# Kernel optimization log

Hardware: AMD Instinct MI355X
Metric: run time of the kernel (lower is better)

Reference implementation:

```python
"""Hybrid bidirectional encoder trunk: 4 interleaved layers (MLA, chunked gMLP, MLA, chunked gMLP), applied with one shared parameter set to two request batches.

Inputs:
  x_prompt (BATCH, SEQ, D_MODEL), x_sample (DEC_BATCH, DEC_SEQ, D_MODEL), plus per-layer weights stacked per mixer type.
Outputs:
  (y_prompt (BATCH, SEQ, D_MODEL), y_sample (DEC_BATCH, DEC_SEQ, D_MODEL)).

Each layer: x + W_out( mixer(RMSNorm(x)) * silu(gate) ), where the mixer input and the SiLU gate come from one combined input projection.
Layer i uses mixer (i mod 2): 0 = multi-head latent attention (low-rank q / kv, decoupled shared rotary key, bidirectional),
1 = chunked gMLP spatial gating (u * (W_s v + b) over 128-position chunks, one full 128x128 W_s per channel group).
A final RMSNorm is applied after the last layer.
"""
import jax, jax.numpy as jnp
from jax import lax

D_MODEL = 1024
BATCH = 8
SEQ = 4096
DEPTH = 4
DEC_BATCH = 2
DEC_SEQ = 8192

N_MIXERS = 2
N_A_LAYERS = (DEPTH + 1) // 2
N_B_LAYERS = DEPTH // 2

A_HEADS = 8
A_Q_LORA = 384
A_KV_LORA = 256
A_NOPE = 128
A_ROPE = 64
A_V = 128
A_WIDTH = A_HEADS * A_V
A_IN = A_Q_LORA + A_KV_LORA + A_ROPE + A_WIDTH
ROPE_THETA = 10000.0
Q_BLOCK = 128

B_WIDTH = 2 * D_MODEL
B_GROUPS = 8
B_GROUP_DIM = B_WIDTH // B_GROUPS
B_CHUNK = 128
B_IN = 3 * B_WIDTH

RMS_EPS = 1e-6
LN_EPS = 1e-5


def rmsnorm(x, g):
    x32 = x.astype(jnp.float32)
    y = x32 * lax.rsqrt(jnp.mean(x32 * x32, axis=-1, keepdims=True) + RMS_EPS)
    return y.astype(x.dtype) * g


def layernorm(x, g, b):
    x32 = x.astype(jnp.float32)
    mu = jnp.mean(x32, axis=-1, keepdims=True)
    xc = x32 - mu
    y = xc * lax.rsqrt(jnp.mean(xc * xc, axis=-1, keepdims=True) + LN_EPS)
    return y.astype(x.dtype) * g + b


def rope_tables(seq, dtype):
    inv = ROPE_THETA ** (-jnp.arange(0, A_ROPE, 2, dtype=jnp.float32) / A_ROPE)
    ang = jnp.arange(seq, dtype=jnp.float32)[:, None] * inv[None, :]
    ang = jnp.concatenate([ang, ang], axis=-1)
    return jnp.cos(ang).astype(dtype), jnp.sin(ang).astype(dtype)


def apply_rope(x, cos, sin):
    half = A_ROPE // 2
    x1, x2 = x[..., :half], x[..., half:]
    rot = jnp.concatenate([-x2, x1], axis=-1)
    return x * cos + rot * sin


def mla_attention(q_nope, q_rope, k_nope, k_rope, v):
    bsz, seq = q_nope.shape[0], q_nope.shape[1]
    nb = seq // Q_BLOCK
    scale = (A_NOPE + A_ROPE) ** -0.5

    def blocks(t):
        return jnp.moveaxis(t.reshape(bsz, nb, Q_BLOCK, *t.shape[2:]), 1, 0)

    def one_block(qb):
        qn, qr = qb
        s = (jnp.einsum('bqhd,bkhd->bhqk', qn, k_nope)
             + jnp.einsum('bqhr,bkr->bhqk', qr, k_rope))
        p = jax.nn.softmax(s.astype(jnp.float32) * scale, axis=-1).astype(v.dtype)
        return jnp.einsum('bhqk,bkhd->bqhd', p, v)

    o = lax.map(one_block, (blocks(q_nope), blocks(q_rope)))
    return jnp.moveaxis(o, 0, 1).reshape(bsz, seq, A_WIDTH)


def mla_layer(x, g, w_in, q_norm, kv_norm, w_q_up, w_kv_up, w_out):
    bsz, seq, _ = x.shape
    h = rmsnorm(x, g)
    proj = h @ w_in
    q_lat, kv_lat, k_rope, gate = jnp.split(
        proj, [A_Q_LORA, A_Q_LORA + A_KV_LORA, A_Q_LORA + A_KV_LORA + A_ROPE], axis=-1)
    q = (rmsnorm(q_lat, q_norm) @ w_q_up).reshape(bsz, seq, A_HEADS, A_NOPE + A_ROPE)
    kv = (rmsnorm(kv_lat, kv_norm) @ w_kv_up).reshape(bsz, seq, A_HEADS, A_NOPE + A_V)
    q_nope, q_rope = q[..., :A_NOPE], q[..., A_NOPE:]
    k_nope, v = kv[..., :A_NOPE], kv[..., A_NOPE:]
    cos, sin = rope_tables(seq, x.dtype)
    q_rope = apply_rope(q_rope, cos[:, None, :], sin[:, None, :])
    k_rope = apply_rope(k_rope, cos, sin)
    o = mla_attention(q_nope, q_rope, k_nope, k_rope, v)
    return x + (o * jax.nn.silu(gate)) @ w_out


def gmlp_layer(x, g, w_in, ln_g, ln_b, w_s, b_s, w_out):
    bsz, seq, _ = x.shape
    nc = seq // B_CHUNK
    h = rmsnorm(x, g)
    u, v, gate = jnp.split(h @ w_in, 3, axis=-1)
    u = jax.nn.gelu(u, approximate=False)
    v = layernorm(jax.nn.gelu(v, approximate=False), ln_g, ln_b)
    vc = v.reshape(bsz, nc, B_CHUNK, B_GROUPS, B_GROUP_DIM)
    sv = jnp.einsum('gpq,bnqgd->bnpgd', w_s, vc) + jnp.transpose(b_s)[:, :, None]
    s = u * sv.reshape(bsz, seq, B_WIDTH)
    return x + (s * jax.nn.silu(gate)) @ w_out


def trunk(x, norm_g, final_g,
          a_w_in, a_q_norm, a_kv_norm, a_w_q_up, a_w_kv_up, a_w_out,
          b_w_in, b_ln_g, b_ln_b, b_w_s, b_b_s, b_w_out):
    for i in range(DEPTH):
        j = i // N_MIXERS
        if i % N_MIXERS == 0:
            x = mla_layer(x, norm_g[i], a_w_in[j], a_q_norm[j], a_kv_norm[j],
                          a_w_q_up[j], a_w_kv_up[j], a_w_out[j])
        else:
            x = gmlp_layer(x, norm_g[i], b_w_in[j], b_ln_g[j], b_ln_b[j],
                           b_w_s[j], b_b_s[j], b_w_out[j])
    return rmsnorm(x, final_g)


def setup_inputs(seed: int = 0) -> dict:
    key = jax.random.key(seed)
    ks = jax.random.split(key, 20)
    f32 = jnp.float32

    def nrm(k, shape, scale):
        return jax.random.normal(k, shape, f32) * scale

    return {
        "x_prompt": nrm(ks[0], (BATCH, SEQ, D_MODEL), 1.0),
        "x_sample": nrm(ks[1], (DEC_BATCH, DEC_SEQ, D_MODEL), 1.0),
        "norm_g": 1.0 + nrm(ks[2], (DEPTH, D_MODEL), 0.02),
        "final_g": 1.0 + nrm(ks[3], (D_MODEL,), 0.02),
        "a_w_in": nrm(ks[4], (N_A_LAYERS, D_MODEL, A_IN), D_MODEL ** -0.5),
        "a_q_norm": 1.0 + nrm(ks[5], (N_A_LAYERS, A_Q_LORA), 0.02),
        "a_kv_norm": 1.0 + nrm(ks[6], (N_A_LAYERS, A_KV_LORA), 0.02),
        "a_w_q_up": nrm(ks[7], (N_A_LAYERS, A_Q_LORA, A_HEADS * (A_NOPE + A_ROPE)), A_Q_LORA ** -0.5),
        "a_w_kv_up": nrm(ks[8], (N_A_LAYERS, A_KV_LORA, A_HEADS * (A_NOPE + A_V)), A_KV_LORA ** -0.5),
        "a_w_out": nrm(ks[9], (N_A_LAYERS, A_WIDTH, D_MODEL), A_WIDTH ** -0.5),
        "b_w_in": nrm(ks[10], (N_B_LAYERS, D_MODEL, B_IN), D_MODEL ** -0.5),
        "b_ln_g": 1.0 + nrm(ks[11], (N_B_LAYERS, B_WIDTH), 0.02),
        "b_ln_b": nrm(ks[12], (N_B_LAYERS, B_WIDTH), 0.02),
        "b_w_s": nrm(ks[13], (N_B_LAYERS, B_GROUPS, B_CHUNK, B_CHUNK), B_CHUNK ** -0.5),
        "b_b_s": 1.0 + nrm(ks[14], (N_B_LAYERS, B_GROUPS, B_CHUNK), 0.02),
        "b_w_out": nrm(ks[15], (N_B_LAYERS, B_WIDTH, D_MODEL), B_WIDTH ** -0.5),
    }


def reference(x_prompt, x_sample, norm_g, final_g,
              a_w_in, a_q_norm, a_kv_norm, a_w_q_up, a_w_kv_up, a_w_out,
              b_w_in, b_ln_g, b_ln_b, b_w_s, b_b_s, b_w_out):
    y_prompt = trunk(x_prompt, norm_g, final_g,
                     a_w_in, a_q_norm, a_kv_norm, a_w_q_up, a_w_kv_up, a_w_out,
                     b_w_in, b_ln_g, b_ln_b, b_w_s, b_b_s, b_w_out)
    y_sample = trunk(x_sample, norm_g, final_g,
                     a_w_in, a_q_norm, a_kv_norm, a_w_q_up, a_w_kv_up, a_w_out,
                     b_w_in, b_ln_g, b_ln_b, b_w_s, b_b_s, b_w_out)
    return (y_prompt, y_sample)
```

## Files before the change

### kernel.hip

```cpp
#include <hip/hip_runtime.h>
#include <hip/hip_cooperative_groups.h>
#include <hip/hip_bf16.h>
#include <cstdio>
#include <cstdint>
namespace cg = cooperative_groups;
namespace pg8 {
#define PG8_LAS __attribute__((address_space(3)))
typedef unsigned short bf16_t;
typedef short bf16x8 __attribute__((ext_vector_type(8)));
typedef float f32x4 __attribute__((ext_vector_type(4)));
typedef unsigned u32x4 __attribute__((ext_vector_type(4)));
constexpr int BM = 256, BK = 64, HALF = 128, HTB = HALF * BK * 2  , STAGE_BYTES = 8 * HTB, NXCD = 8, WGM = 8;

__host__ __device__ __forceinline__ int lds_byte(int r, int c) { const int st = (r >> 4) * 2 + (c >> 5), rr = r & 15, cc = c & 31, ob = rr * 64 + cc * 2; return st * 1024 + (ob ^ (((ob >> 9) & 1) << 5)); }
__host__ __device__ __forceinline__ void stage_rc(int b, int& R, int& C) { const int st = b / 1024, sb = b % 1024, swz = sb ^ (((sb >> 9) & 1) << 5); R = (st >> 1) * 16 + swz / 64; C = (st & 1) * 32 + (swz % 64) / 2; }
__host__ __device__ __forceinline__ int perm32(int rho) { const int n = rho >> 4, i = rho & 15; return 8 * (i >> 2) + 4 * n + (i & 3); }

struct Unit { int pm, pn; };
struct Gemm { const bf16_t* A; const bf16_t* Bt; int M, N, K; };

struct StaticOrder {
    int nM, nN, nwg, G, c;
    __host__ __device__ void init(int M, int N, int G_, int c_) { nM = M / BM; nN = N / BM; nwg = nM * nN; G = G_; c = c_; }
    __host__ __device__ bool next(int i, Unit& u) const {
// ... 331 lines not shown
#undef PG8_LDA
#undef PG8_LDB
#undef PG8_MMA
#undef PG8_WAIT_V
#undef PG8_WAIT_L
#undef PG8_BAR
#undef PG8_SCHED
}
}
namespace att {
using bf16x8 = __attribute__((ext_vector_type(8))) short;
using s16x4  = __attribute__((ext_vector_type(4))) short;
using f32x16 = __attribute__((ext_vector_type(16))) float;
using u32x4  = __attribute__((ext_vector_type(4))) unsigned;
typedef unsigned short bf16_t;
constexpr int NW = 8, QBLK = 32, KVBLK = 64;
constexpr float SCALE = 0.07216878364870322f;
constexpr float THR = 8.f;
constexpr int LDQ = 1536, LDKV = 2048, LDKR = 64, LDG = 1024;
constexpr int SHM_V = KVBLK * 128 * 2, SHM_K = KVBLK * 192 * 2, SHM_ATTN = 3 * SHM_V + 3 * SHM_K + NW * 64 * 4 + NW * 4096;
#define KSWZ(row, colB) ((row) * 384 + ((colB) ^ ((((row) >> 1) & 7) << 4)))
#define SBAR() __builtin_amdgcn_sched_barrier(0)
__device__ __forceinline__ int crow(int r, int hi) { return (r & 3) + 8 * (r >> 2) + 4 * hi; }
__device__ __forceinline__ unsigned cvtpk(float lo, float hi) { unsigned r; asm volatile("v_cvt_pk_bf16_f32 %0, %1, %2" : "=v"(r) : "v"(lo), "v"(hi)); return r; }
__device__ __forceinline__ void partialSM(f32x16& p0, f32x16& p1, float& m_reg, float& mn, float& alpha) {
  constexpr float C = SCALE * 1.4426950408889634f;
  float pmax = p0[0];
#pragma unroll
  for (int r = 1; r < 16; ++r) pmax = fmaxf(pmax, p0[r]);
#pragma unroll
  for (int r = 0; r < 16; ++r) pmax = fmaxf(pmax, p1[r]);
  { auto rr = __builtin_amdgcn_permlane32_swap(__float_as_uint(pmax), __float_as_uint(pmax), false, false);
    pmax = fmaxf(__uint_as_float(rr[0]), __uint_as_float(rr[1])); }
  if (__builtin_expect(__all(pmax - m_reg <= THR / SCALE), 1)) { mn = m_reg; alpha = 1.f; }
  else { mn = fmaxf(m_reg, pmax); alpha = __builtin_amdgcn_exp2f((m_reg - mn) * C); m_reg = mn; }
  float mnC = -mn * C;
#pragma unroll
  for (int r = 0; r < 16; ++r) p0[r] = fmaf(p0[r], C, mnC);
#pragma unroll
  for (int r = 0; r < 16; ++r) p1[r] = fmaf(p1[r], C, mnC);
#pragma unroll
  for (int r = 0; r < 16; ++r) p0[r] = __builtin_amdgcn_exp2f(p0[r]);
}
__device__ __forceinline__ void finishSM(f32x16& p0, f32x16& p1, float alpha, float& l_reg, bf16x8& pa0, bf16x8& pa1, bf16x8& pa2, bf16x8& pa3) {
#pragma unroll
  for (int r = 0; r < 16; ++r) p1[r] = __builtin_amdgcn_exp2f(p1[r]);
  float ps = 0;
#pragma unroll
  for (int r = 0; r < 16; ++r) ps += p0[r];
#pragma unroll
  for (int r = 0; r < 16; ++r) ps += p1[r];
  { auto rr = __builtin_amdgcn_permlane32_swap(__float_as_uint(ps), __float_as_uint(ps), false, false);
    ps = __uint_as_float(rr[0]) + __uint_as_float(rr[1]); }
  l_reg = l_reg * alpha + ps;
#define PK4(P, BASE, OUT) do { unsigned a0 = cvtpk(P[BASE + 0], P[BASE + 1]), a1 = cvtpk(P[BASE + 2], P[BASE + 3]);   \
    unsigned b0 = cvtpk(P[BASE + 4], P[BASE + 5]), b1 = cvtpk(P[BASE + 6], P[BASE + 7]);                              \
    auto r0 = __builtin_amdgcn_permlane32_swap(a0, b0, false, false); auto r1 = __builtin_amdgcn_permlane32_swap(a1, b1, false, false); \
    u32x4 w = {r0[0], r1[0], r0[1], r1[1]}; OUT = *reinterpret_cast<bf16x8*>(&w); } while (0)
  PK4(p0, 0, pa0); PK4(p0, 8, pa1); PK4(p1, 0, pa2); PK4(p1, 8, pa3);
#undef PK4
}
__device__ __forceinline__ void qkt(f32x16& p0, f32x16& p1, const char* Ks, const bf16x8* qr, const char* qrl, int r32, int hi) {
  p0 = f32x16{}; p1 = f32x16{};
#pragma unroll
  for (int d0 = 0; d0 < 8; ++d0) { int cb = (d0 * 16 + hi * 8) * 2;
    bf16x8 b0 = *reinterpret_cast<const bf16x8*>(Ks + KSWZ(r32, cb));
    bf16x8 b1 = *reinterpret_cast<const bf16x8*>(Ks + KSWZ(32 + r32, cb));
    p0 = __builtin_amdgcn_mfma_f32_32x32x16_bf16(b0, qr[d0], p0, 0, 0, 0);
    p1 = __builtin_amdgcn_mfma_f32_32x32x16_bf16(b1, qr[d0], p1, 0, 0, 0); }
#pragma unroll
  for (int d0 = 8; d0 < 12; ++d0) { int cb = (d0 * 16 + hi * 8) * 2;
    bf16x8 b0 = *reinterpret_cast<const bf16x8*>(Ks + KSWZ(r32, cb));
    bf16x8 b1 = *reinterpret_cast<const bf16x8*>(Ks + KSWZ(32 + r32, cb));
    bf16x8 qf = *reinterpret_cast<const bf16x8*>(qrl + (((2 * (d0 - 8) + hi) ^ ((r32 >> 1) & 7)) << 4));
    p0 = __builtin_amdgcn_mfma_f32_32x32x16_bf16(b0, qf, p0, 0, 0, 0);
    p1 = __builtin_amdgcn_mfma_f32_32x32x16_bf16(b1, qf, p1, 0, 0, 0); }
}
__device__ __forceinline__ int v_st(int k, int c) { const int kk = (k & ~0xC) | ((k & 4) << 1) | ((k & 8) >> 1); return ((kk >> 3) * 4 + (c >> 5)) * 512 + ((kk & 7) * 32 + (c & 31)) * 2; }
__device__ __forceinline__ int v_rd_base(int lane) { return ((lane & 3) << 3) | (((lane >> 2) & 3) << 6) | (((lane >> 4) & 1) << 5) | (((lane >> 5) & 1) << 8); }
constexpr int v_rd_off(int d0, int ks, int half) { return d0 * 512 + ks * 4096 + half * 2048; }
template <int OFF> __device__ __forceinline__ s16x4 tr_read(int vb) {
  s16x4 r; asm volatile("ds_read_b64_tr_b16 %0, %1 offset:%2" : "=&v"(r) : "v"(vb), "i"(OFF) : "memory"); return r;
}
template <int KS> __device__ __forceinline__ void pv_ks(f32x16* o, int vb, bf16x8 pa) {
  const s16x4 l0 = tr_read<v_rd_off(0, KS, 0)>(vb), h0 = tr_read<v_rd_off(0, KS, 1)>(vb), l1 = tr_read<v_rd_off(1, KS, 0)>(vb), h1 = tr_read<v_rd_off(1, KS, 1)>(vb);
  const s16x4 l2 = tr_read<v_rd_off(2, KS, 0)>(vb), h2 = tr_read<v_rd_off(2, KS, 1)>(vb), l3 = tr_read<v_rd_off(3, KS, 0)>(vb), h3 = tr_read<v_rd_off(3, KS, 1)>(vb);
  asm volatile("s_waitcnt lgkmcnt(0)" ::: "memory"); SBAR();
#define PK(L, H) (bf16x8){L[0], L[1], L[2], L[3], H[0], H[1], H[2], H[3]}
  o[0] = __builtin_amdgcn_mfma_f32_32x32x16_bf16(pa, PK(l0, h0), o[0], 0, 0, 0);
  o[1] = __builtin_amdgcn_mfma_f32_32x32x16_bf16(pa, PK(l1, h1), o[1], 0, 0, 0);
  o[2] = __builtin_amdgcn_mfma_f32_32x32x16_bf16(pa, PK(l2, h2), o[2], 0, 0, 0);
  o[3] = __builtin_amdgcn_mfma_f32_32x32x16_bf16(pa, PK(l3, h3), o[3], 0, 0, 0);
#undef PK
}
__device__ __forceinline__ void pv_d0(f32x16* o, int vb, bf16x8 pa0, bf16x8 pa1, bf16x8 pa2, bf16x8 pa3) {
  pv_ks<0>(o, vb, pa0); pv_ks<1>(o, vb, pa1); pv_ks<2>(o, vb, pa2); pv_ks<3>(o, vb, pa3);
}
__device__ __forceinline__ void attn_unit(const bf16_t* __restrict__ Qb, const bf16_t* __restrict__ Kn, const bf16_t* __restrict__ Vh, const bf16_t* __restrict__ Kr,
                                          bf16_t* GO, int seq, char* lds, const int tid) {
  const int wid = tid >> 6, lane = tid & 63, r32 = lane & 31, hi = lane >> 5;
  char* V_lds = lds; char* K_lds = lds + 3 * SHM_V;
  float* ws = (float*)(lds + 3 * SHM_V + 3 * SHM_K) + wid * 64; float* li_l = ws; float* al_l = ws + 32;
  if (wid < 4) __builtin_amdgcn_s_setprio(2); else __builtin_amdgcn_s_setprio(0);
  float m_reg = -1e30f, l_reg = 0; f32x16 o[4] = {}; bf16x8 qr[8];
  char* qrl = lds + 3 * SHM_V + 3 * SHM_K + NW * 64 * 4 + wid * 4096 + r32 * 128;
  const bf16_t* Qw = Qb + (long)(wid * QBLK + r32) * LDQ + hi * 8;
#pragma unroll
  for (int d0 = 0; d0 < 8; ++d0) qr[d0] = *reinterpret_cast<const bf16x8*>(Qw + d0 * 16);
#pragma unroll
  for (int d0 = 8; d0 < 12; ++d0) *reinterpret_cast<bf16x8*>(qrl + (((2 * (d0 - 8) + hi) ^ ((r32 >> 1) & 7)) << 4)) = *reinterpret_cast<const bf16x8*>(Qw + d0 * 16);
  const int sr = tid >> 4, sc = (tid & 15) * 8, vst0 = v_st(sr, sc), vst1 = v_st(32 + sr, sc);
  const int rr = tid >> 3, rc = (tid & 7) * 8;
  const int vb0 = (int)(uintptr_t)V_lds + v_rd_base(lane);
  const unsigned offkv = (unsigned)(sr * LDKV + sc) * 2u, offkr = (unsigned)(rr * LDKR + rc) * 2u;
  struct { bf16x8 vs0, vs1, ks0, ks1, kr; } sr_[1];
#define SLOAD(i, k0) do { const char* kb_ = (const char*)Kn + (size_t)(k0) * (LDKV * 2); const char* kr_ = (const char*)Kr + (size_t)(k0) * (LDKR * 2); \
    sr_[i].vs0 = *(const bf16x8*)(kb_ + 256 + offkv); sr_[i].vs1 = *(const bf16x8*)(kb_ + 32 * LDKV * 2 + 256 + offkv); \
    sr_[i].ks0 = *(const bf16x8*)(kb_ + offkv); sr_[i].ks1 = *(const bf16x8*)(kb_ + 32 * LDKV * 2 + offkv); \
    sr_[i].kr = *(const bf16x8*)(kr_ + offkr); } while (0)
#define SWRITE(b, i) do { *(bf16x8*)(V_lds + (b) * SHM_V + vst0) = sr_[i].vs0;          \
    *(bf16x8*)(V_lds + (b) * SHM_V + vst1) = sr_[i].vs1; int kc = sc * 2;               \
    *(bf16x8*)(K_lds + (b) * SHM_K + KSWZ(sr, kc)) = sr_[i].ks0;                       \
    *(bf16x8*)(K_lds + (b) * SHM_K + KSWZ(32 + sr, kc)) = sr_[i].ks1;                  \
    *(bf16x8*)(K_lds + (b) * SHM_K + KSWZ(rr, 256 + rc * 2)) = sr_[i].kr; } while (0)
#define SWAIT() asm volatile("s_waitcnt vmcnt(0)" ::: "memory")
#define RESC(a) do { if (__any((a) < 1.f)) { if (hi == 0) al_l[r32] = (a); asm volatile("s_waitcnt lgkmcnt(0)" ::: "memory"); \
    _Pragma("unroll") for (int d = 0; d < 4; ++d) _Pragma("unroll") for (int r = 0; r < 16; ++r) o[d][r] *= al_l[crow(r, hi)]; } } while (0)
  f32x16 pA0, pA1, pB0, pB1; float mnA, mnB, alA, alB; bf16x8 pa0, pa1, pa2, pa3; const int NT = seq / KVBLK;
#define LBAR() do { asm volatile("s_waitcnt lgkmcnt(0)" ::: "memory"); __builtin_amdgcn_s_barrier(); asm volatile("" ::: "memory"); } while (0)
  SLOAD(0, 0); SWRITE(0, 0); SLOAD(0, KVBLK); LBAR();
  qkt(pA0, pA1, K_lds, qr, qrl, r32, hi); partialSM(pA0, pA1, m_reg, mnA, alA);
  SWRITE(1, 0); if (2 < NT) SLOAD(0, 2 * KVBLK); LBAR();
  int bc = 1;
  for (int j = 1; j + 1 < NT; j += 2) {
    const int bp = bc == 0 ? 2 : bc - 1, bn = bc == 2 ? 0 : bc + 1;
    SBAR(); qkt(pB0, pB1, K_lds + bc * SHM_K, qr, qrl, r32, hi);
    finishSM(pA0, pA1, alA, l_reg, pa0, pa1, pa2, pa3); SBAR();
    SWRITE(bn, 0); SLOAD(0, (j + 2) * KVBLK); SBAR();
    pv_d0(o, vb0 + bp * SHM_V, pa0, pa1, pa2, pa3); partialSM(pB0, pB1, m_reg, mnB, alB);
    RESC(alB); LBAR();
    SBAR(); qkt(pA0, pA1, K_lds + bn * SHM_K, qr, qrl, r32, hi);
    finishSM(pB0, pB1, alB, l_reg, pa0, pa1, pa2, pa3); SBAR();
    SWRITE(bp, 0); if (j + 3 < NT) SLOAD(0, (j + 3) * KVBLK); SBAR();
    pv_d0(o, vb0 + bc * SHM_V, pa0, pa1, pa2, pa3); partialSM(pA0, pA1, m_reg, mnA, alA);
    RESC(alA); LBAR();
    bc = bp;
  }
  { const int bp = bc == 0 ? 2 : bc - 1;
    SBAR(); qkt(pB0, pB1, K_lds + bc * SHM_K, qr, qrl, r32, hi);
    finishSM(pA0, pA1, alA, l_reg, pa0, pa1, pa2, pa3); SBAR();
    pv_d0(o, vb0 + bp * SHM_V, pa0, pa1, pa2, pa3); partialSM(pB0, pB1, m_reg, mnB, alB);
    RESC(alB);
    finishSM(pB0, pB1, alB, l_reg, pa0, pa1, pa2, pa3); SBAR();
    pv_d0(o, vb0 + bc * SHM_V, pa0, pa1, pa2, pa3); }
#undef LBAR
  if (hi == 0) li_l[r32] = l_reg; asm volatile("s_waitcnt lgkmcnt(0)" ::: "memory");
  {
    const int erow = lane >> 3, ec8 = (lane & 7) * 8;
    bf16_t* gbase = GO + (long)(wid * QBLK + erow) * LDG + ec8;
    char* stg = qrl - r32 * 128;
    u32x4 gt[2][4];
#pragma unroll
    for (int half = 0; half < 2; ++half)
#pragma unroll
      for (int it = 0; it < 4; ++it) gt[half][it] = *(const u32x4*)(gbase + (long)(it * 8) * LDG + 64 * half);
    float rli[16];
#pragma unroll
    for (int r = 0; r < 16; ++r) rli[r] = __builtin_amdgcn_rcpf(li_l[crow(r, hi)]);
#pragma unroll
    for (int half = 0; half < 2; ++half) {
#pragma unroll
      for (int r = 0; r < 16; ++r) { const int orow = crow(r, hi);
        *(bf16_t*)(stg + orow * 128 + r32 * 2) = (bf16_t)(cvtpk(o[2 * half][r] * rli[r], 0.f) & 0xffffu);
        *(bf16_t*)(stg + orow * 128 + (32 + r32) * 2) = (bf16_t)(cvtpk(o[2 * half + 1][r] * rli[r], 0.f) & 0xffffu); }
      asm volatile("s_waitcnt lgkmcnt(0)" ::: "memory");
#pragma unroll
      for (int it = 0; it < 4; ++it) {
        const u32x4 ov = *(const u32x4*)(stg + (it * 8 + erow) * 128 + ec8 * 2); const u32x4 gv_ = gt[half][it];
        u32x4 w;
// ... 301 lines not shown
        for (int i = 0; i < 8; ++i) {
            const int id = tid + 512 * i, p = id >> 5, c0 = (id & 31) * 8;
            const v4u sv = *(const v4u*)(VT + p * 528 + c0 * 2); const v4u uu = ugr[i];
            v4u w;
            w.x = pk2(__uint_as_float(uu.x << 16) * __uint_as_float(sv.x << 16), __uint_as_float(uu.x & 0xffff0000u) * __uint_as_float(sv.x & 0xffff0000u));
            w.y = pk2(__uint_as_float(uu.y << 16) * __uint_as_float(sv.y << 16), __uint_as_float(uu.y & 0xffff0000u) * __uint_as_float(sv.y & 0xffff0000u));
            w.z = pk2(__uint_as_float(uu.z << 16) * __uint_as_float(sv.z << 16), __uint_as_float(uu.z & 0xffff0000u) * __uint_as_float(sv.z & 0xffff0000u));
            w.w = pk2(__uint_as_float(uu.w << 16) * __uint_as_float(sv.w << 16), __uint_as_float(uu.w & 0xffff0000u) * __uint_as_float(sv.w & 0xffff0000u));
            *(v4u*)((char*)ugp + (size_t)i * 65536 + voffu) = w;
        }
        __syncthreads();
        if (nxt >= total) break;
        ui = nxt;
    }
#undef SP_GVP
#undef SP_LOADGV
}

#ifndef PROBE_SITE
#define PROBE_SITE (-1)
#endif
constexpr size_t WS_CTL = 500 * MiB, CTL_BYTES = 16384;
constexpr size_t WS_DUMMY = 468 * MiB;
struct Params {
    const float* xp; const float* xs; const float* norm_g; const float* final_g;
    const float* a_w_in; const float* a_q_norm; const float* a_kv_norm; const float* a_w_q_up; const float* a_w_kv_up; const float* a_w_out;
    const float* b_w_in; const float* b_ln_g; const float* b_ln_b; const float* b_w_s; const float* b_b_s; const float* b_w_out;
    float* out; unsigned char* ws; int ph_lo, ph_hi, probe, pad;
};

#define PARG(f) ({ const __attribute__((address_space(4))) Params* q_ = (const __attribute__((address_space(4))) Params*)__builtin_amdgcn_kernarg_segment_ptr(); asm volatile("" : "+s"(q_)); q_->f; })
#define WSP(off) (PARG(ws) + (off))
__global__ void __launch_bounds__(NTHR, 2) mk_fwd(Params Punused) {
    extern __shared__ __attribute__((aligned(16))) unsigned char lds[];
    cg::grid_group grid = cg::this_grid();
    const int wave = __builtin_amdgcn_readfirstlane((int)threadIdx.x >> 6);
#define MK_LANE() ({ int l_; asm volatile("v_mbcnt_lo_u32_b32 %0, -1, 0\n\tv_mbcnt_hi_u32_b32 %0, -1, %0" : "=v"(l_)); l_; })
    const int G = gridDim.x, bid = blockIdx.x;
    const int gw = bid * NWAVES + wave, NGW = G * NWAVES;
    const int lo = PARG(ph_lo), hi = PARG(ph_hi);
    int k = 0;
    { volatile LAS unsigned* misc = (volatile LAS unsigned*)((LAS unsigned char*)lds + LDS_MISC); if (threadIdx.x < 4) misc[threadIdx.x] = 0u; __syncthreads(); }
    const XcdBarrier xbar = xcd_barrier_post((unsigned*)WSP(WS_CTL), (volatile LAS unsigned*)((LAS unsigned char*)lds + LDS_MISC), threadIdx.x == 0);
    if (PARG(ph_hi) < 0) grid.sync();
    const int probe = PARG(probe);
#define REP(site) for (int rep = (probe == (site) ? 0 : 1); rep < 2; ++rep)
#define PH_ON (k >= lo && k < hi)
#define PH_NEXT do { ++k; if (k > lo && k < hi) { xcd_barrier(xbar, wave == 0 && MK_LANE() == 0); } } while (0)
#define ROPE ((f32x2*)WSP(WS_ROPE))
#define STATS ((pg8::fx_t*)WSP(WS_STATS))
#define H ((bf16*)WSP(WS_H))
#define XBA ((bf16*)PARG(out))
#define Qb ((bf16*)WSP(WS_H))
#define GATE ((bf16*)WSP(WS_GATE))
#define QLAT ((bf16*)WSP(WS_QLAT))
#define KVLAT ((bf16*)WSP(WS_KVLAT))
#define KROPE ((bf16*)WSP(WS_KROPE))
#define KVb ((bf16*)WSP(WS_KV))
#define Q_0 ((bf16*)WSP(WS_H))
#define Q_1 ((bf16*)WSP(WS_Q1))
#define KV_0 ((bf16*)WSP(WS_KV))
#define KV_1 ((bf16*)((unsigned char*)PARG(out) + 96 * MiB))
#define GV_0 ((bf16*)WSP(WS_GV))
#define GV_1 ((bf16*)((unsigned char*)PARG(out) + 96 * MiB))
#define UG ((bf16*)WSP(WS_UG))
#define GV ((bf16*)WSP(WS_GV))

    if (PH_ON) REP(0) {
        const int lane = MK_LANE(), tid = wave * 64 + lane;
        LAS float* scr = (LAS float*)((LAS unsigned char*)lds + wave * 16384);
        constexpr int I_AIN = 16 * 56, I_QUP = 6 * 48, I_KVUP = 4 * 64, I_AOUT = 16 * 32, I_BIN = 16 * 192, I_BOUT = 32 * 32;
        constexpr int I_LAYER = I_AIN + I_QUP + I_KVUP + I_AOUT + I_BIN + I_BOUT;
        for (int it = gw; it < 2 * I_LAYER; it += NGW) {
            const int j = it / I_LAYER; int r = it % I_LAYER;
            if (r < I_AIN) { transpose_item(PARG(a_w_in) + (size_t)j * 1024 * 1728, 1024, 1728, 1792, (bf16*)(WSP(0) + WS_AIN) + (size_t)j * 1792 * 1024, scr, r, lane, 1, PARG(norm_g) + (2 * j) * DM); continue; } r -= I_AIN;
            if (r < I_QUP) { transpose_item(PARG(a_w_q_up) + (size_t)j * 384 * 1536, 384, 1536, 1536, (bf16*)(WSP(0) + WS_QUP) + (size_t)j * 1536 * 384, scr, r, lane, 2, PARG(a_q_norm) + j * 384); continue; } r -= I_QUP;
            if (r < I_KVUP) { transpose_item(PARG(a_w_kv_up) + (size_t)j * 256 * 2048, 256, 2048, 2048, (bf16*)(WSP(0) + WS_KVUP) + (size_t)j * 2048 * 256, scr, r, lane, 0, PARG(a_kv_norm) + j * 256); continue; } r -= I_KVUP;
            if (r < I_AOUT) { transpose_item(PARG(a_w_out) + (size_t)j * 1024 * 1024, 1024, 1024, 1024, (bf16*)(WSP(0) + WS_AOUT) + (size_t)j * 1024 * 1024, scr, r, lane, 0, nullptr); continue; } r -= I_AOUT;
            if (r < I_BIN) { transpose_item(PARG(b_w_in) + (size_t)j * 1024 * 6144, 1024, 6144, 6144, (bf16*)(WSP(0) + WS_BIN) + (size_t)j * 6144 * 1024, scr, r, lane, 3, PARG(norm_g) + (2 * j + 1) * DM); continue; } r -= I_BIN;
            transpose_item(PARG(b_w_out) + (size_t)j * 2048 * 1024, 2048, 1024, 1024, (bf16*)(WSP(0) + WS_BOUT) + (size_t)j * 1024 * 2048, scr, r, lane, 0, nullptr);
        }
        const int gt = bid * NTHR + tid, NGT = G * NTHR;
        for (int i = gt; i < 2 * 8 * 128 * 128; i += NGT) ((bf16*)(WSP(0) + WS_WS))[i] = (bf16)f2bf(PARG(b_w_s)[i]);
        for (int i = gt; i < 11 * M_TOT; i += NGT) STATS[i + (i >= 8 * M_TOT ? M_TOT : 0)] = 0ull;
        for (int i = gt; i < 8192 * 32; i += NGT) {
            const int pos = i >> 5, ii = i & 31;
            const float inv = (float)exp2(-(double)ii * (13.287712379549449 / 32.0));
            const float ang = (float)pos * inv;
            const double t = (double)ang * 0.15915494309189535; const float fr = (float)(t - rint(t));
            ROPE[i] = (f32x2){__builtin_amdgcn_cosf(fr), __builtin_amdgcn_sinf(fr)};
        }
        norm_phase(PARG(xp), PARG(xs) - (size_t)M_G0 * DM, PARG(norm_g), XBA, STATS + (size_t)8 * M_TOT, gw, NGW, lane);
    }
    PH_NEXT;

#pragma nounroll
    for (int L = 0; L < 4; ++L) {
        const int j = L >> 1;
        if ((L & 1) == 0) {
            pg8::fx_t* ssq_q = STATS + (size_t)(0 + j) * M_TOT; pg8::fx_t* ssq_kv = STATS + (size_t)(2 + j) * M_TOT;
            if (PH_ON) {
                pg8::Gemm g{XBA, (const bf16*)(WSP(0) + WS_AIN) + (size_t)j * 1792 * 1024, M_TOT, 1792, 1024}; pg8::StaticOrder S; S.init(M_TOT, 1792, G, bid);
                pg8::EpiAIn E{QLAT, KVLAT, KROPE, GATE, ssq_q, ssq_kv, (const pg8::f32x2*)ROPE, STATS + (size_t)(8 + L) * M_TOT};
                pg8::gemm_phase<pg8::EpiAIn, pg8::StaticOrder, true, true>((LAS unsigned char*)lds, g, S, E, wave * 64 + MK_LANE());
            }
            PH_NEXT;
            if (PH_ON) {
                { pg8::Gemm g{QLAT, (const bf16*)(WSP(0) + WS_QUP) + (size_t)j * 1536 * 384, M_TOT, 1536, 384}; pg8::StaticOrder S; S.init(M_TOT, 1536, G, bid);
                  pg8::EpiQUp E{Q_0, Q_1 - (size_t)M_G0 * 1536, ssq_q, (const pg8::f32x2*)ROPE};
                  pg8::gemm_phase<pg8::EpiQUp, pg8::StaticOrder, true, false>((LAS unsigned char*)lds, g, S, E, wave * 64 + MK_LANE()); }
                { pg8::Gemm g{KVLAT, (const bf16*)(WSP(0) + WS_KVUP) + (size_t)j * 2048 * 256, M_TOT, 2048, 256}; pg8::StaticOrder S; S.init(M_TOT, 2048, G, bid);
                  pg8::EpiKvUp E{KV_0, KV_1 - (size_t)M_G0 * 2048, ssq_kv};
                  pg8::gemm_phase<pg8::EpiKvUp, pg8::StaticOrder, true, false>((LAS unsigned char*)lds, g, S, E, wave * 64 + MK_LANE()); }
            }
            PH_NEXT;
            if (PH_ON) {
#pragma nounroll
                for (int gi = 0; gi < 2; ++gi) {
                    const int grow0 = gi ? M_G0 : 0;
                    const int seq = gi ? 8192 : 4096, nb = gi ? 2 : 8, nqb = seq / 256, total = nb * 8 * nqb;
                    for (int i = 0; i * G + bid < total; ++i) {
                        int pair, qb;
                        if (G == 256) { const int xcd = bid & 7, slot = bid >> 3, ppx = (256 / nqb) / 8; pair = (i * 8 + xcd) * ppx + slot / nqb; qb = slot % nqb; }
                        else { const int ui = i * G + bid; pair = ui / nqb; qb = ui % nqb; }
                        const int b = pair >> 3, h = pair & 7; const size_t lrow_b = (size_t)b * seq, qrow_l = lrow_b + (size_t)qb * 256;
                        const bf16* Qg = gi ? Q_1 : Q_0; const bf16* KVg = gi ? KV_1 : KV_0;
                        __syncthreads();
                        att::attn_unit(Qg + qrow_l * 1536 + h * 192, KVg + lrow_b * 2048 + h * 256, KVg + lrow_b * 2048 + h * 256 + 128, KROPE + ((size_t)grow0 + lrow_b) * 64,
                                       GATE + ((size_t)grow0 + qrow_l) * 1024 + h * 128, seq, (char*)lds, wave * 64 + MK_LANE());
                    }
                }
            }
            PH_NEXT;
            if (PH_ON) {
                pg8::Gemm g{GATE, (const bf16*)(WSP(0) + WS_AOUT) + (size_t)j * 1024 * 1024, M_TOT, 1024, 1024}; pg8::StaticOrder S; S.init(M_TOT, 1024, G, bid);
                pg8::EpiResid E{XBA, H, (float*)nullptr, STATS + (size_t)(8 + L + 1) * M_TOT};
                pg8::gemm_phase<pg8::EpiResid, pg8::StaticOrder, true, true>((LAS unsigned char*)lds, g, S, E, wave * 64 + MK_LANE());
            }
            PH_NEXT;
        } else {
            pg8::fx_t* s1 = STATS + (size_t)(4 + j) * M_TOT; pg8::fx_t* s2 = STATS + (size_t)(6 + j) * M_TOT;
            if (PH_ON) {
                pg8::Gemm g{H, (const bf16*)(WSP(0) + WS_BIN) + (size_t)j * 6144 * 1024, M_TOT, 6144, 1024}; pg8::StaticOrder S; S.init(M_TOT, 6144, G, bid);
                pg8::EpiBIn E{GV_0, GV_1 - (size_t)M_G0 * 2048, UG, s1, s2, STATS + (size_t)(8 + L) * M_TOT};
                pg8::gemm_phase<pg8::EpiBIn, pg8::StaticOrder, true, true>((LAS unsigned char*)lds, g, S, E, wave * 64 + MK_LANE());
            }
            PH_NEXT;
            if (PH_ON) {
                spatial_phase((char*)lds, GV_0, GV_1, UG, s1, s2, (const bf16*)(WSP(0) + WS_WS) + (size_t)j * 8 * 128 * 128, PARG(b_ln_g) + j * 2048, PARG(b_ln_b) + j * 2048, PARG(b_b_s) + j * 8 * 128, bid, G, wave * 64 + MK_LANE());
            }
            PH_NEXT;
            if (PH_ON) REP(7) {
                pg8::Gemm g{UG, (const bf16*)(WSP(0) + WS_BOUT) + (size_t)j * 1024 * 2048, M_TOT, 1024, 2048}; pg8::StaticOrder S; S.init(M_TOT, 1024, G, bid);
                pg8::EpiResid E{H, XBA, L < 3 ? (float*)nullptr : PARG(out), rep ? STATS + (size_t)(8 + (L < 3 ? L + 1 : 0)) * M_TOT : (pg8::fx_t*)WSP(WS_DUMMY)};
                pg8::gemm_phase<pg8::EpiResid, pg8::StaticOrder, true, true>((LAS unsigned char*)lds, g, S, E, wave * 64 + MK_LANE());
            }
            PH_NEXT;
        }
    }
    if (PH_ON) {
        const int lane = MK_LANE();
        float* outp = PARG(out); const f32x4* gr = (const f32x4*)PARG(final_g) + lane;
        int m = gw;
        for (; m + 3 * NGW < M_TOT; m += 4 * NGW) {
            f32x4 v[4][4];
#pragma unroll
            for (int r = 0; r < 4; ++r) { const f32x4* xr = (const f32x4*)(outp + (size_t)(m + r * NGW) * DM) + lane;
#pragma unroll
                for (int jj = 0; jj < 4; ++jj) v[r][jj] = xr[64 * jj]; }
            f32x4 gg[4];
#pragma unroll
            for (int jj = 0; jj < 4; ++jj) gg[jj] = gr[64 * jj];
#pragma unroll
            for (int r = 0; r < 4; ++r) { float s_ = 0.f;
#pragma unroll
                for (int jj = 0; jj < 4; ++jj) s_ += (v[r][jj].x * v[r][jj].x + v[r][jj].y * v[r][jj].y) + (v[r][jj].z * v[r][jj].z + v[r][jj].w * v[r][jj].w);
                const float rstd = 1.0f / sqrtf(wave_sum(s_) * (1.0f / 1024.0f) + 1e-6f);
                f32x4* orow = (f32x4*)(outp + (size_t)(m + r * NGW) * DM) + lane;
#pragma unroll
                for (int jj = 0; jj < 4; ++jj) orow[64 * jj] = v[r][jj] * rstd * gg[jj]; }
        }
        for (; m < M_TOT; m += NGW) rms_row<true>(outp + (size_t)m * DM, PARG(final_g), nullptr, outp + (size_t)m * DM, lane);
    }
}

extern "C" void kernel_launch(void* const* d_in, const int* in_sizes, int n_in, void* d_out, int out_size, void* d_ws, size_t ws_size, hipStream_t stream) {
    static int grid = 0;
    if (grid == 0) {
        if (n_in != 16 || out_size != M_TOT * DM || ws_size < 509 * MiB) { fprintf(stderr, "kernel_launch: unexpected shapes: n_in %d out %d ws %zu (need >= %zu)\n", n_in, out_size, ws_size, (size_t)WS_END); grid = -1; return; }
        int dev = 0, cus = 0, per_cu = 0;
        hipGetDevice(&dev); hipDeviceGetAttribute(&cus, hipDeviceAttributeMultiprocessorCount, dev);
        if (hipFuncSetAttribute((const void*)mk_fwd, hipFuncAttributeMaxDynamicSharedMemorySize, LDS_BYTES) != hipSuccess) { fprintf(stderr, "kernel_launch: hipFuncSetAttribute failed\n"); grid = -1; return; }
        if (hipOccupancyMaxActiveBlocksPerMultiprocessor(&per_cu, (const void*)mk_fwd, NTHR, LDS_BYTES) != hipSuccess || per_cu < 1) { fprintf(stderr, "kernel_launch: occupancy query gave %d\n", per_cu); per_cu = 1; }
        (void)hipGetLastError();
        grid = cus;
        fprintf(stderr, "kernel_launch: cus %d per_cu %d grid %d\n", cus, per_cu, grid);
    }
    if (grid < 0) return;
    if (hipMemsetAsync((char*)d_ws + WS_CTL, 0, CTL_BYTES, stream) != hipSuccess) { fprintf(stderr, "kernel_launch: memset failed\n"); return; }
    Params p{};
    p.xp = (const float*)d_in[0]; p.xs = (const float*)d_in[1]; p.norm_g = (const float*)d_in[2]; p.final_g = (const float*)d_in[3];
    p.a_w_in = (const float*)d_in[4]; p.a_q_norm = (const float*)d_in[5]; p.a_kv_norm = (const float*)d_in[6]; p.a_w_q_up = (const float*)d_in[7]; p.a_w_kv_up = (const float*)d_in[8]; p.a_w_out = (const float*)d_in[9];
    p.b_w_in = (const float*)d_in[10]; p.b_ln_g = (const float*)d_in[11]; p.b_ln_b = (const float*)d_in[12]; p.b_w_s = (const float*)d_in[13]; p.b_b_s = (const float*)d_in[14]; p.b_w_out = (const float*)d_in[15];
    p.out = (float*)d_out; p.ws = (unsigned char*)d_ws; p.ph_lo = 0; p.ph_hi = 1000; p.probe = PROBE_SITE;
    void* args[] = {&p};
    const hipError_t e = hipLaunchCooperativeKernel((const void*)mk_fwd, dim3(grid), dim3(NTHR), args, LDS_BYTES, stream);
    if (e != hipSuccess) fprintf(stderr, "kernel_launch: cooperative launch failed: %s (grid %d)\n", hipGetErrorString(e), grid);
}
```

Measured before the change: 6.456 ms.

## Fuse final RMSNorm sum-of-squares into last out-projection epilogue, reorder PV MFMAs

The last layer's output-projection epilogue now writes the residual sum to the bf16 hidden buffer and accumulates per-row sum-of-squares into a new stats slot, instead of writing the fp32 output. The final RMSNorm phase then reads the bf16 rows and the precomputed statistic, so it no longer reads fp32 rows and does a wave reduction. Separately, the PV MFMA loop is reordered to go output-block by output-block, accumulating four k-steps into one accumulator. This adds a stats slot and roughly 1 MiB of workspace, and it rounds the final residual to bf16 before normalization, which may slightly change accuracy.

```diff
diff --git a/kernel.hip b/kernel.hip
--- a/kernel.hip
+++ b/kernel.hip
@@ -437,19 +437,19 @@
 template <int OFF> __device__ __forceinline__ s16x4 tr_read(int vb) {
   s16x4 r; asm volatile("ds_read_b64_tr_b16 %0, %1 offset:%2" : "=&v"(r) : "v"(vb), "i"(OFF) : "memory"); return r;
 }
-template <int KS> __device__ __forceinline__ void pv_ks(f32x16* o, int vb, bf16x8 pa) {
-  const s16x4 l0 = tr_read<v_rd_off(0, KS, 0)>(vb), h0 = tr_read<v_rd_off(0, KS, 1)>(vb), l1 = tr_read<v_rd_off(1, KS, 0)>(vb), h1 = tr_read<v_rd_off(1, KS, 1)>(vb);
-  const s16x4 l2 = tr_read<v_rd_off(2, KS, 0)>(vb), h2 = tr_read<v_rd_off(2, KS, 1)>(vb), l3 = tr_read<v_rd_off(3, KS, 0)>(vb), h3 = tr_read<v_rd_off(3, KS, 1)>(vb);
+template <int D0> __device__ __forceinline__ void pv_one(f32x16& od, int vb, bf16x8 pa0, bf16x8 pa1, bf16x8 pa2, bf16x8 pa3) {
+  const s16x4 l0 = tr_read<v_rd_off(D0, 0, 0)>(vb), h0 = tr_read<v_rd_off(D0, 0, 1)>(vb), l1 = tr_read<v_rd_off(D0, 1, 0)>(vb), h1 = tr_read<v_rd_off(D0, 1, 1)>(vb);
+  const s16x4 l2 = tr_read<v_rd_off(D0, 2, 0)>(vb), h2 = tr_read<v_rd_off(D0, 2, 1)>(vb), l3 = tr_read<v_rd_off(D0, 3, 0)>(vb), h3 = tr_read<v_rd_off(D0, 3, 1)>(vb);
   asm volatile("s_waitcnt lgkmcnt(0)" ::: "memory"); SBAR();
 #define PK(L, H) (bf16x8){L[0], L[1], L[2], L[3], H[0], H[1], H[2], H[3]}
-  o[0] = __builtin_amdgcn_mfma_f32_32x32x16_bf16(pa, PK(l0, h0), o[0], 0, 0, 0);
-  o[1] = __builtin_amdgcn_mfma_f32_32x32x16_bf16(pa, PK(l1, h1), o[1], 0, 0, 0);
-  o[2] = __builtin_amdgcn_mfma_f32_32x32x16_bf16(pa, PK(l2, h2), o[2], 0, 0, 0);
-  o[3] = __builtin_amdgcn_mfma_f32_32x32x16_bf16(pa, PK(l3, h3), o[3], 0, 0, 0);
+  od = __builtin_amdgcn_mfma_f32_32x32x16_bf16(pa0, PK(l0, h0), od, 0, 0, 0);
+  od = __builtin_amdgcn_mfma_f32_32x32x16_bf16(pa1, PK(l1, h1), od, 0, 0, 0);
+  od = __builtin_amdgcn_mfma_f32_32x32x16_bf16(pa2, PK(l2, h2), od, 0, 0, 0);
+  od = __builtin_amdgcn_mfma_f32_32x32x16_bf16(pa3, PK(l3, h3), od, 0, 0, 0);
 #undef PK
 }
 __device__ __forceinline__ void pv_d0(f32x16* o, int vb, bf16x8 pa0, bf16x8 pa1, bf16x8 pa2, bf16x8 pa3) {
-  pv_ks<0>(o, vb, pa0); pv_ks<1>(o, vb, pa1); pv_ks<2>(o, vb, pa2); pv_ks<3>(o, vb, pa3);
+  pv_one<0>(o[0], vb, pa0, pa1, pa2, pa3); pv_one<1>(o[1], vb, pa0, pa1, pa2, pa3); pv_one<2>(o[2], vb, pa0, pa1, pa2, pa3); pv_one<3>(o[3], vb, pa0, pa1, pa2, pa3);
 }
 __device__ __forceinline__ void attn_unit(const bf16_t* __restrict__ Qb, const bf16_t* __restrict__ Kn, const bf16_t* __restrict__ Vh, const bf16_t* __restrict__ Kr,
                                           bf16_t* GO, int seq, char* lds, const int tid) {
@@ -917,7 +917,7 @@
         }
         const int gt = bid * NTHR + tid, NGT = G * NTHR;
         for (int i = gt; i < 2 * 8 * 128 * 128; i += NGT) ((bf16*)(WSP(0) + WS_WS))[i] = (bf16)f2bf(PARG(b_w_s)[i]);
-        for (int i = gt; i < 11 * M_TOT; i += NGT) STATS[i + (i >= 8 * M_TOT ? M_TOT : 0)] = 0ull;
+        for (int i = gt; i < 12 * M_TOT; i += NGT) STATS[i + (i >= 8 * M_TOT ? M_TOT : 0)] = 0ull;
         for (int i = gt; i < 8192 * 32; i += NGT) {
             const int pos = i >> 5, ii = i & 31;
             const float inv = (float)exp2(-(double)ii * (13.287712379549449 / 32.0));
@@ -987,7 +987,7 @@
             PH_NEXT;
             if (PH_ON) REP(7) {
                 pg8::Gemm g{UG, (const bf16*)(WSP(0) + WS_BOUT) + (size_t)j * 1024 * 2048, M_TOT, 1024, 2048}; pg8::StaticOrder S; S.init(M_TOT, 1024, G, bid);
-                pg8::EpiResid E{H, XBA, L < 3 ? (float*)nullptr : PARG(out), rep ? STATS + (size_t)(8 + (L < 3 ? L + 1 : 0)) * M_TOT : (pg8::fx_t*)WSP(WS_DUMMY)};
+                pg8::EpiResid E{H, L < 3 ? XBA : H, (float*)nullptr, rep ? STATS + (size_t)(8 + L + 1) * M_TOT : (pg8::fx_t*)WSP(WS_DUMMY)};
                 pg8::gemm_phase<pg8::EpiResid, pg8::StaticOrder, true, true>((LAS unsigned char*)lds, g, S, E, wave * 64 + MK_LANE());
             }
             PH_NEXT;
@@ -995,34 +995,37 @@
     }
     if (PH_ON) {
         const int lane = MK_LANE();
-        float* outp = PARG(out); const f32x4* gr = (const f32x4*)PARG(final_g) + lane;
+        float* outp = PARG(out); const f32x4* gr = (const f32x4*)PARG(final_g);
+        const pg8::fx_t* ssqf = STATS + (size_t)12 * M_TOT;
+        f32x4 g0[2], g1[2];
+#pragma unroll
+        for (int jj = 0; jj < 2; ++jj) { g0[jj] = gr[(64 * jj + lane) * 2]; g1[jj] = gr[(64 * jj + lane) * 2 + 1]; }
         int m = gw;
-        for (; m + 3 * NGW < M_TOT; m += 4 * NGW) {
-            f32x4 v[4][4];
-#pragma unroll
-            for (int r = 0; r < 4; ++r) { const f32x4* xr = (const f32x4*)(outp + (size_t)(m + r * NGW) * DM) + lane;
-#pragma unroll
-                for (int jj = 0; jj < 4; ++jj) v[r][jj] = xr[64 * jj]; }
-            f32x4 gg[4];
-#pragma unroll
-            for (int jj = 0; jj < 4; ++jj) gg[jj] = gr[64 * jj];
-#pragma unroll
-            for (int r = 0; r < 4; ++r) { float s_ = 0.f;
-#pragma unroll
-                for (int jj = 0; jj < 4; ++jj) s_ += (v[r][jj].x * v[r][jj].x + v[r][jj].y * v[r][jj].y) + (v[r][jj].z * v[r][jj].z + v[r][jj].w * v[r][jj].w);
-                const float rstd = 1.0f / sqrtf(wave_sum(s_) * (1.0f / 1024.0f) + 1e-6f);
-                f32x4* orow = (f32x4*)(outp + (size_t)(m + r * NGW) * DM) + lane;
-#pragma unroll
-                for (int jj = 0; jj < 4; ++jj) orow[64 * jj] = v[r][jj] * rstd * gg[jj]; }
-        }
-        for (; m < M_TOT; m += NGW) rms_row<true>(outp + (size_t)m * DM, PARG(final_g), nullptr, outp + (size_t)m * DM, lane);
+        for (; m + 7 * NGW < M_TOT; m += 8 * NGW) {
+            v4u xb[8][2]; float rs_[8];
+#pragma unroll
+            for (int r = 0; r < 8; ++r) { const v4u* xr = (const v4u*)(H + (size_t)(m + r * NGW) * DM); xb[r][0] = xr[lane]; xb[r][1] = xr[64 + lane]; rs_[r] = pg8::fx_get(ssqf + m + r * NGW); }
+#pragma unroll
+            for (int r = 0; r < 8; ++r) { const float rstd = 1.0f / sqrtf(rs_[r] * (1.0f / 1024.0f) + 1e-6f); f32x4* orow = (f32x4*)(outp + (size_t)(m + r * NGW) * DM);
+#pragma unroll
+                for (int jj = 0; jj < 2; ++jj) { const v4u x = xb[r][jj];
+                    const f32x4 x0 = {__uint_as_float(x.x << 16), __uint_as_float(x.x & 0xffff0000u), __uint_as_float(x.y << 16), __uint_as_float(x.y & 0xffff0000u)};
+                    const f32x4 x1 = {__uint_as_float(x.z << 16), __uint_as_float(x.z & 0xffff0000u), __uint_as_float(x.w << 16), __uint_as_float(x.w & 0xffff0000u)};
+                    orow[(64 * jj + lane) * 2] = x0 * rstd * g0[jj]; orow[(64 * jj + lane) * 2 + 1] = x1 * rstd * g1[jj]; } }
+        }
+        for (; m < M_TOT; m += NGW) { const float rstd = 1.0f / sqrtf(pg8::fx_get(ssqf + m) * (1.0f / 1024.0f) + 1e-6f); const v4u* xr = (const v4u*)(H + (size_t)m * DM); f32x4* orow = (f32x4*)(outp + (size_t)m * DM);
+#pragma unroll
+            for (int jj = 0; jj < 2; ++jj) { const v4u x = xr[64 * jj + lane];
+                const f32x4 x0 = {__uint_as_float(x.x << 16), __uint_as_float(x.x & 0xffff0000u), __uint_as_float(x.y << 16), __uint_as_float(x.y & 0xffff0000u)};
+                const f32x4 x1 = {__uint_as_float(x.z << 16), __uint_as_float(x.z & 0xffff0000u), __uint_as_float(x.w << 16), __uint_as_float(x.w & 0xffff0000u)};
+                orow[(64 * jj + lane) * 2] = x0 * rstd * g0[jj]; orow[(64 * jj + lane) * 2 + 1] = x1 * rstd * g1[jj]; } }
     }
 }
 
 extern "C" void kernel_launch(void* const* d_in, const int* in_sizes, int n_in, void* d_out, int out_size, void* d_ws, size_t ws_size, hipStream_t stream) {
     static int grid = 0;
     if (grid == 0) {
-        if (n_in != 16 || out_size != M_TOT * DM || ws_size < 509 * MiB) { fprintf(stderr, "kernel_launch: unexpected shapes: n_in %d out %d ws %zu (need >= %zu)\n", n_in, out_size, ws_size, (size_t)WS_END); grid = -1; return; }
+        if (n_in != 16 || out_size != M_TOT * DM || ws_size < 510 * MiB) { fprintf(stderr, "kernel_launch: unexpected shapes: n_in %d out %d ws %zu (need >= %zu)\n", n_in, out_size, ws_size, (size_t)WS_END); grid = -1; return; }
         int dev = 0, cus = 0, per_cu = 0;
         hipGetDevice(&dev); hipDeviceGetAttribute(&cus, hipDeviceAttributeMultiprocessorCount, dev);
         if (hipFuncSetAttribute((const void*)mk_fwd, hipFuncAttributeMaxDynamicSharedMemorySize, LDS_BYTES) != hipSuccess) { fprintf(stderr, "kernel_launch: hipFuncSetAttribute failed\n"); grid = -1; return; }
```

New measurement: 6.335 ms. No clear change (-1.9%).
